# Kernel optimization log

Hardware: AMD Instinct MI355X
Metric: run time of the kernel (lower is better)

Reference implementation:

```python
"""Hybrid chunk-causal streaming-encoder block with parallel head groups (Hymba-style).

Each layer:
  n   = RMSNorm(x)
  z   = n @ w_in  (one combined input projection, columns partitioned between the
        multi-head latent attention group and the differential attention group)
  o_A = MLA(z_A)   16 heads, low-rank q / kv latents, decoupled shared rotary key
  o_B = DiffAttn(z_B) 8 heads, two softmax maps per head, learned lambda
  h   = x + concat(o_A, o_B) @ w_o
  out = h + SwiGLU(RMSNorm(h))
All attention is chunk-causal (CHUNK = 64): a query in chunk c sees keys of chunks <= c.

Inputs: x (BATCH, SEQ, D_MODEL) float32 and per-layer parameters stacked on a leading
DEPTH axis. Output: (BATCH, SEQ, D_MODEL).
"""
import math
import jax, jax.numpy as jnp
from jax import lax
import numpy as np

D_MODEL = 4096
BATCH = 1
SEQ = 8192
DEPTH = 1

CHUNK = 64
Q_BLOCK = 128
ROPE_THETA = 10000.0
EPS = 1e-6
MIX_WIDTH = D_MODEL
MLA_HEADS = 16
MLA_Q_LORA = 768
MLA_KV_LORA = 512
MLA_NOPE = 128
MLA_ROPE = 64
MLA_QK = MLA_NOPE + MLA_ROPE
MLA_V = 128
MLA_SCALE = 1.0 / math.sqrt(MLA_QK)
DIFF_HEADS = 8
DIFF_HEAD_DIM = 128
DIFF_V = 2 * DIFF_HEAD_DIM
DIFF_SCALE = 1.0 / math.sqrt(DIFF_HEAD_DIM)
DIFF_QK_COLS = 2 * DIFF_HEADS * DIFF_HEAD_DIM
DIFF_V_COLS = DIFF_HEADS * DIFF_V
IN_SIZES = (MLA_Q_LORA, MLA_KV_LORA, MLA_ROPE, DIFF_QK_COLS, DIFF_QK_COLS, DIFF_V_COLS)
D_IN = MLA_Q_LORA + MLA_KV_LORA + MLA_ROPE + 2 * DIFF_QK_COLS + DIFF_V_COLS
D_FF = -(-8 * D_MODEL // (3 * 256)) * 256


def _rms_norm(t, g):
    tf = t.astype(jnp.float32)
    y = tf * lax.rsqrt(jnp.mean(tf * tf, axis=-1, keepdims=True) + EPS)
    return (y * g.astype(jnp.float32)).astype(t.dtype)


def _rope(t, pos):
    half = t.shape[-1] // 2
    inv_freq = ROPE_THETA ** (-jnp.arange(half, dtype=jnp.float32) / half)
    ang = pos.astype(jnp.float32)[:, None] * inv_freq[None, :]
    cos = jnp.cos(ang)[:, None, :]
    sin = jnp.sin(ang)[:, None, :]
    tf = t.astype(jnp.float32)
    t1, t2 = tf[..., :half], tf[..., half:]
    return jnp.concatenate([t1 * cos - t2 * sin, t2 * cos + t1 * sin], axis=-1).astype(t.dtype)


def _to_blocks(t):
    b, s = t.shape[:2]
    return jnp.moveaxis(t.reshape((b, s // Q_BLOCK, Q_BLOCK) + t.shape[2:]), 1, 0)


def _from_blocks(o):
    o = jnp.moveaxis(o, 0, 1)
    return o.reshape((o.shape[0], o.shape[1] * o.shape[2]) + o.shape[3:])


def _chunk_softmax(s, blk):
    q_pos = blk * Q_BLOCK + jnp.arange(Q_BLOCK)
    k_pos = jnp.arange(s.shape[-1])
    allowed = (k_pos[None, :] // CHUNK) <= (q_pos[:, None] // CHUNK)
    s = jnp.where(allowed, s, jnp.finfo(jnp.float32).min)
    return jax.nn.softmax(s, axis=-1)


def _mla_attend(q, k, v):
    def body(args):
        qb, blk = args
        s = jnp.einsum('bqhd,bkhd->bhqk', qb, k, preferred_element_type=jnp.float32) * MLA_SCALE
        p = _chunk_softmax(s, blk)
        return jnp.einsum('bhqk,bkhd->bqhd', p.astype(v.dtype), v)
    nb = q.shape[1] // Q_BLOCK
    return _from_blocks(lax.map(body, (_to_blocks(q), jnp.arange(nb))))


def _diff_attend(q1, q2, k1, k2, v, lam):
    def body(args):
        qb1, qb2, blk = args
        s1 = jnp.einsum('bqhd,bkhd->bhqk', qb1, k1, preferred_element_type=jnp.float32) * DIFF_SCALE
        s2 = jnp.einsum('bqhd,bkhd->bhqk', qb2, k2, preferred_element_type=jnp.float32) * DIFF_SCALE
        p = _chunk_softmax(s1, blk) - lam * _chunk_softmax(s2, blk)
        return jnp.einsum('bhqk,bkhd->bqhd', p.astype(v.dtype), v)
    nb = q1.shape[1] // Q_BLOCK
    return _from_blocks(lax.map(body, (_to_blocks(q1), _to_blocks(q2), jnp.arange(nb))))


def setup_inputs(seed: int = 0) -> dict:
    key = jax.random.key(seed)
    ks = jax.random.split(key, 22)
    f32 = jnp.float32

    def w(k, fan_in, fan_out):
        return jax.random.normal(k, (DEPTH, fan_in, fan_out), f32) * fan_in ** -0.5

    def gain(k, n):
        return 1.0 + 0.02 * jax.random.normal(k, (DEPTH, n), f32)

    def lam_vec(k):
        return 0.1 * jax.random.normal(k, (DEPTH, DIFF_HEAD_DIM), f32)

    return {
        "x": jax.random.normal(ks[0], (BATCH, SEQ, D_MODEL), f32),
        "attn_norm_g": gain(ks[1], D_MODEL),
        "w_in": w(ks[2], D_MODEL, D_IN),
        "q_latent_norm_g": gain(ks[3], MLA_Q_LORA),
        "kv_latent_norm_g": gain(ks[4], MLA_KV_LORA),
        "w_uq": w(ks[5], MLA_Q_LORA, MLA_HEADS * MLA_QK),
        "w_ukv": w(ks[6], MLA_KV_LORA, MLA_HEADS * (MLA_NOPE + MLA_V)),
        "mla_q_norm_g": gain(ks[7], MLA_QK),
        "mla_k_norm_g": gain(ks[8], MLA_QK),
        "diff_q_norm_g": gain(ks[9], DIFF_HEAD_DIM),
        "diff_k_norm_g": gain(ks[10], DIFF_HEAD_DIM),
        "lambda_q1": lam_vec(ks[11]),
        "lambda_k1": lam_vec(ks[12]),
        "lambda_q2": lam_vec(ks[13]),
        "lambda_k2": lam_vec(ks[14]),
        "diff_subln_g": gain(ks[15], DIFF_V),
        "w_o": w(ks[16], MIX_WIDTH, D_MODEL),
        "ffn_norm_g": gain(ks[17], D_MODEL),
        "w_gate": w(ks[18], D_MODEL, D_FF),
        "w_up": w(ks[19], D_MODEL, D_FF),
        "w_down": w(ks[20], D_FF, D_MODEL),
    }


def reference(x, attn_norm_g, w_in, q_latent_norm_g, kv_latent_norm_g, w_uq, w_ukv,
              mla_q_norm_g, mla_k_norm_g, diff_q_norm_g, diff_k_norm_g,
              lambda_q1, lambda_k1, lambda_q2, lambda_k2, diff_subln_g, w_o,
              ffn_norm_g, w_gate, w_up, w_down):
    b, s, _ = x.shape
    pos = jnp.arange(s)
    split_idx = list(np.cumsum(IN_SIZES)[:-1])
    h = x
    for layer in range(DEPTH):
        lambda_init = 0.8 - 0.6 * math.exp(-0.3 * layer)
        n = _rms_norm(h, attn_norm_g[layer])
        z = n @ w_in[layer]
        c_q, c_kv, k_pe, dq, dk, dv = jnp.split(z, split_idx, axis=-1)

        q = (_rms_norm(c_q, q_latent_norm_g[layer]) @ w_uq[layer]).reshape(b, s, MLA_HEADS, MLA_QK)
        kv = (_rms_norm(c_kv, kv_latent_norm_g[layer]) @ w_ukv[layer]).reshape(b, s, MLA_HEADS, MLA_NOPE + MLA_V)
        k_nope, v_a = kv[..., :MLA_NOPE], kv[..., MLA_NOPE:]
        k_pe = jnp.broadcast_to(k_pe[:, :, None, :], (b, s, MLA_HEADS, MLA_ROPE))
        k = jnp.concatenate([k_nope, k_pe], axis=-1)
        q = _rms_norm(q, mla_q_norm_g[layer])
        k = _rms_norm(k, mla_k_norm_g[layer])
        q = jnp.concatenate([q[..., :MLA_NOPE], _rope(q[..., MLA_NOPE:], pos)], axis=-1)
        k = jnp.concatenate([k[..., :MLA_NOPE], _rope(k[..., MLA_NOPE:], pos)], axis=-1)
        o_a = _mla_attend(q, k, v_a).reshape(b, s, MLA_HEADS * MLA_V)

        dq = _rope(_rms_norm(dq.reshape(b, s, 2 * DIFF_HEADS, DIFF_HEAD_DIM), diff_q_norm_g[layer]), pos)
        dk = _rope(_rms_norm(dk.reshape(b, s, 2 * DIFF_HEADS, DIFF_HEAD_DIM), diff_k_norm_g[layer]), pos)
        dq = dq.reshape(b, s, DIFF_HEADS, 2, DIFF_HEAD_DIM)
        dk = dk.reshape(b, s, DIFF_HEADS, 2, DIFF_HEAD_DIM)
        dv = dv.reshape(b, s, DIFF_HEADS, DIFF_V)
        lam = (jnp.exp(jnp.sum(lambda_q1[layer].astype(jnp.float32) * lambda_k1[layer].astype(jnp.float32)))
               - jnp.exp(jnp.sum(lambda_q2[layer].astype(jnp.float32) * lambda_k2[layer].astype(jnp.float32)))
               + lambda_init)
        o_b = _diff_attend(dq[..., 0, :], dq[..., 1, :], dk[..., 0, :], dk[..., 1, :], dv, lam)
        o_b = (_rms_norm(o_b, diff_subln_g[layer]) * (1.0 - lambda_init)).reshape(b, s, DIFF_HEADS * DIFF_V)

        h = h + jnp.concatenate([o_a, o_b], axis=-1) @ w_o[layer]

        m = _rms_norm(h, ffn_norm_g[layer])
        h = h + (jax.nn.silu(m @ w_gate[layer]) * (m @ w_up[layer])) @ w_down[layer]
    return h
```

## Files before the change

### kernel.hip

```cpp
#include <hip/hip_runtime.h>
#include <hip/hip_cooperative_groups.h>
#include <cstdio>
#include <cstdint>
#include <cmath>
namespace cg = cooperative_groups;
namespace pg8 {
#define PG8_LAS __attribute__((address_space(3)))
typedef unsigned short bf16_t;
typedef short bf16x8 __attribute__((ext_vector_type(8)));
typedef float f32x4 __attribute__((ext_vector_type(4)));
typedef unsigned u32x4 __attribute__((ext_vector_type(4)));
constexpr int BM = 256, BK = 64, HALF = 128, HTB = HALF * BK * 2  , STAGE_BYTES = 8 * HTB, NXCD = 8, WGM = 8;

__host__ __device__ __forceinline__ int lds_byte(int r, int c) { const int st = (r >> 4) * 2 + (c >> 5), rr = r & 15, cc = c & 31, ob = rr * 64 + cc * 2; return st * 1024 + (ob ^ (((ob >> 9) & 1) << 5)); }
__host__ __device__ __forceinline__ void stage_rc(int b, int& R, int& C) { const int st = b / 1024, sb = b % 1024, swz = sb ^ (((sb >> 9) & 1) << 5); R = (st >> 1) * 16 + swz / 64; C = (st & 1) * 32 + (swz % 64) / 2; }
__host__ __device__ __forceinline__ int perm32(int rho) { const int n = rho >> 4, i = rho & 15; return 8 * (i >> 2) + 4 * n + (i & 3); }

struct Unit { int pm, pn; };
struct Gemm { const bf16_t* A; const bf16_t* Bt; int M, N, K; };

struct StaticOrder {
    int nM, nN, nwg, G, c;
    __host__ __device__ void init(int M, int N, int G_, int c_) { nM = M / BM; nN = N / BM; nwg = nM * nN; G = G_; c = c_; }
    __host__ __device__ bool next(int i, Unit& u) const {
// ... 149 lines not shown
struct EpiResF32 {
    static constexpr bool PERM = false, AFTER_DRAIN = false;
    const float* base; float* out; int ldc;
    __device__ __forceinline__ void operator()(const f32x4 (&acc)[2][2][4][2], const Unit& u, int wr, int wc, int fr, int fq) const {
        const int col0 = u.pn * BM + wc * 32 + 4 * fq;
#pragma unroll
        for (int ai = 0; ai < 2; ++ai)
#pragma unroll
            for (int m = 0; m < 4; ++m) { const int r = u.pm * BM + ai * HALF + wr * 64 + m * 16 + fr; const size_t off = (size_t)r * ldc + col0;
#pragma unroll
                for (int bj = 0; bj < 2; ++bj)
#pragma unroll
                    for (int n = 0; n < 2; ++n) { const f32x4 b = *(const f32x4*)(base + off + bj * HALF + n * 16); *(f32x4*)(out + off + bj * HALF + n * 16) = b + acc[ai][bj][m][n]; } }
    }
};
struct EpiHb {
    static constexpr bool PERM = true, AFTER_DRAIN = false;
    const float* base; bf16_t* hb; int ldc;
    __device__ __forceinline__ void operator()(const f32x4 (&acc)[2][2][4][2], const Unit& u, int wr, int wc, int fr, int fq) const {
        const int row0 = u.pm * BM + wr * 64 + fr, col0 = u.pn * BM + wc * 32 + 8 * fq;
#pragma unroll
        for (int ai = 0; ai < 2; ++ai)
#pragma unroll
            for (int m = 0; m < 4; ++m) { const size_t off = (size_t)(row0 + ai * HALF + m * 16) * ldc + col0;
#pragma unroll
                for (int bj = 0; bj < 2; ++bj) { const f32x4 h0 = *(const f32x4*)(base + off + bj * HALF) + acc[ai][bj][m][0], h1 = *(const f32x4*)(base + off + bj * HALF + 4) + acc[ai][bj][m][1];
                    u32x4 w; w.x = pk_bf16(h0[0], h0[1]); w.y = pk_bf16(h0[2], h0[3]); w.z = pk_bf16(h1[0], h1[1]); w.w = pk_bf16(h1[2], h1[3]);
                    *(u32x4*)(hb + off + bj * HALF) = w; } }
    }
};
struct EpiOutHb {
    static constexpr bool PERM = false, AFTER_DRAIN = false;
    const bf16_t* hb; float* out; int ldc;
    __device__ __forceinline__ void operator()(const f32x4 (&acc)[2][2][4][2], const Unit& u, int wr, int wc, int fr, int fq) const {
        typedef unsigned u32x2e __attribute__((ext_vector_type(2)));
        const int col0 = u.pn * BM + wc * 32 + 4 * fq;
#pragma unroll
        for (int ai = 0; ai < 2; ++ai)
#pragma unroll
            for (int m = 0; m < 4; ++m) { const int r = u.pm * BM + ai * HALF + wr * 64 + m * 16 + fr; const size_t off = (size_t)r * ldc + col0;
#pragma unroll
                for (int bj = 0; bj < 2; ++bj)
#pragma unroll
                    for (int n = 0; n < 2; ++n) { const u32x2e w = *(const u32x2e*)(hb + off + bj * HALF + n * 16);
                        const f32x4 b = {__uint_as_float(w.x << 16), __uint_as_float(w.x & 0xffff0000u), __uint_as_float(w.y << 16), __uint_as_float(w.y & 0xffff0000u)};
                        *(f32x4*)(out + off + bj * HALF + n * 16) = b + acc[ai][bj][m][n]; } }
    }
};
struct EpiSwiGLU {
    static constexpr bool PERM = true, AFTER_DRAIN = false;
    bf16_t* O; int ldc; const float* rowss; float invk, eps;
    __device__ __forceinline__ static float act(float g, float u) { return g * u * __builtin_amdgcn_rcpf(1.0f + __builtin_amdgcn_exp2f(-1.4426950408889634f * g)); }
    __device__ __forceinline__ void operator()(const f32x4 (&acc)[2][2][4][2], const Unit& u, int wr, int wc, int fr, int fq) const {
        const int row0 = u.pm * BM + wr * 64 + fr, col0 = u.pn * HALF + wc * 32 + 8 * fq;
        float rs[2][4];
#pragma unroll
        for (int ai = 0; ai < 2; ++ai)
#pragma unroll
            for (int m = 0; m < 4; ++m) rs[ai][m] = rowss[row0 + ai * HALF + m * 16];
#pragma unroll
        for (int ai = 0; ai < 2; ++ai)
#pragma unroll
            for (int m = 0; m < 4; ++m) { bf16_t* rowp = O + (size_t)(row0 + ai * HALF + m * 16) * ldc + col0;
                const float r1 = 1.0f / sqrtf(rs[ai][m] * invk + eps);
                const f32x4 g0 = acc[ai][0][m][0] * r1, g1 = acc[ai][0][m][1] * r1, u0 = acc[ai][1][m][0] * r1, u1 = acc[ai][1][m][1] * r1;
                u32x4 w; w.x = pk_bf16(act(g0[0], u0[0]), act(g0[1], u0[1])); w.y = pk_bf16(act(g0[2], u0[2]), act(g0[3], u0[3]));
                w.z = pk_bf16(act(g1[0], u1[0]), act(g1[1], u1[1])); w.w = pk_bf16(act(g1[2], u1[2]), act(g1[3], u1[3]));
                *(u32x4*)(rowp) = w; }
    }
};
}

#define GAS __attribute__((address_space(1)))
#define LAS __attribute__((address_space(3)))
typedef unsigned short bf16;
typedef unsigned u32x4 __attribute__((ext_vector_type(4)));
typedef unsigned u32x2 __attribute__((ext_vector_type(2)));
typedef float f32x4 __attribute__((ext_vector_type(4)));
typedef short bf16x8 __attribute__((ext_vector_type(8)));
typedef float f32x16 __attribute__((ext_vector_type(16)));
// ... 20 lines not shown
constexpr size_t WS_CKVN = WS_CQN + (size_t)SEQ * 768 * 2;
constexpr size_t WS_QRAW = WS_CKVN + (size_t)SEQ * 512 * 2;
constexpr size_t WS_KVRAW = WS_QRAW + (size_t)SEQ * 3072 * 2;
constexpr size_t WS_R1END = WS_KVRAW + (size_t)SEQ * 4096 * 2;
constexpr size_t WS_QA = WS_R1;
constexpr size_t WS_KA = WS_QA + (size_t)SEQ * 3072 * 2;
constexpr size_t WS_VAT = WS_KA + (size_t)SEQ * 3072 * 2;
static_assert(WS_VAT + (size_t)SEQ * 2048 * 2 <= WS_QRAW, "QA|KA|VAT overlay z|cqn|ckvn only");
constexpr size_t WS_OC = WS_QRAW;
constexpr size_t WS_ACT = WS_R1;
static_assert(WS_ACT + (size_t)SEQ * DFF * 2 <= WS_R1END, "act inside R1");
constexpr size_t WS_QD = WS_R1END;
constexpr size_t WS_KD = WS_QD + (size_t)SEQ * 2048 * 2;
constexpr size_t WS_VDT = WS_KD + (size_t)SEQ * 2048 * 2;
constexpr size_t WS_KPE = WS_VDT + (size_t)SEQ * 2048 * 2;
constexpr size_t WS_ROWSS = WS_KPE + (size_t)SEQ * 64 * 2;
constexpr size_t WS_END = WS_ROWSS + (size_t)SEQ * 4;

struct Args { const float* in[21]; float* out; unsigned char* ws; float invf[64]; int ph_lo, ph_hi; };
static_assert(sizeof(Args) == 21 * 8 + 8 + 8 + 256 + 8, "Args has no padding");

__device__ __forceinline__ float wave_sum(float v) {
#pragma unroll
    for (int o = 1; o < 64; o <<= 1) v += __shfl_xor(v, o);
    return v;
}
__device__ __forceinline__ float bflo(unsigned w) { return __uint_as_float(w << 16); }
__device__ __forceinline__ float bfhi(unsigned w) { return __uint_as_float(w & 0xffff0000u); }
__device__ __forceinline__ void unpack8(const u32x4 a, float (&v)[8]) {
    v[0] = bflo(a.x); v[1] = bfhi(a.x); v[2] = bflo(a.y); v[3] = bfhi(a.y); v[4] = bflo(a.z); v[5] = bfhi(a.z); v[6] = bflo(a.w); v[7] = bfhi(a.w);
}
__device__ __forceinline__ u32x4 pack8(const float (&v)[8]) {
// ... 14 lines not shown
#pragma unroll
        for (int i = 0; i < 8; ++i) t[i] = *(const f32x4*)(W + (size_t)(k0 + kq + 8 * i) * N + n0 + n4);
#pragma unroll
        for (int i = 0; i < 8; ++i) { LAS float* d = scr + (kq + 8 * i) * 33 + n4; d[0] = t[i].x; d[1] = t[i].y; d[2] = t[i].z; d[3] = t[i].w; }
    }
    asm volatile("s_waitcnt lgkmcnt(0)" ::: "memory");
    const int c = lane & 7;
    const int rbase = (mode == 0) ? n0 : (((n0 >> 7) << 8) + (n0 & 127) + (mode == 2 ? 128 : 0));
#pragma unroll
    for (int j = 0; j < 4; ++j) { const int n = (lane >> 3) + 8 * j; const LAS float* s = scr + (8 * c) * 33 + n;
        u32x4 o; o.x = pg8::pk_bf16(s[0 * 33], s[1 * 33]); o.y = pg8::pk_bf16(s[2 * 33], s[3 * 33]); o.z = pg8::pk_bf16(s[4 * 33], s[5 * 33]); o.w = pg8::pk_bf16(s[6 * 33], s[7 * 33]);
        *(u32x4*)(WT + (size_t)(rbase + n) * K + k0 + 8 * c) = o; }
    asm volatile("s_waitcnt lgkmcnt(0)" ::: "memory");
}
struct ItemRegs { f32x4 t[8]; };
__device__ __forceinline__ void item_load(ItemRegs& R, const float* W, int N, int item, int lane, const float* gk = nullptr) {
    const int nblk = N / 32, kb = item / nblk, nb = item % nblk, k0 = 64 * kb, n0 = 32 * nb, kq = lane >> 3, n4 = (lane & 7) * 4;
#pragma unroll
    for (int i = 0; i < 8; ++i) { R.t[i] = *(const f32x4*)(W + (size_t)(k0 + kq + 8 * i) * N + n0 + n4); if (gk) R.t[i] = R.t[i] * gk[k0 + kq + 8 * i]; }
}
__device__ __forceinline__ void item_store(const ItemRegs& R, int K, int N, bf16* WT, int mode, LAS float* scr, int item, int lane) {
    const int nblk = N / 32, kb = item / nblk, nb = item % nblk, k0 = 64 * kb, n0 = 32 * nb, kq = lane >> 3, n4 = (lane & 7) * 4;
#pragma unroll
    for (int i = 0; i < 8; ++i) { LAS float* d = scr + (kq + 8 * i) * 33 + n4; d[0] = R.t[i].x; d[1] = R.t[i].y; d[2] = R.t[i].z; d[3] = R.t[i].w; }
    asm volatile("s_waitcnt lgkmcnt(0)" ::: "memory");
    const int c = lane & 7;
    const int rbase = (mode == 0) ? n0 : (((n0 >> 7) << 8) + (n0 & 127) + (mode == 2 ? 128 : 0));
#pragma unroll
    for (int j = 0; j < 4; ++j) { const int n = (lane >> 3) + 8 * j; const LAS float* s = scr + (8 * c) * 33 + n;
        u32x4 o; o.x = pg8::pk_bf16(s[0 * 33], s[1 * 33]); o.y = pg8::pk_bf16(s[2 * 33], s[3 * 33]); o.z = pg8::pk_bf16(s[4 * 33], s[5 * 33]); o.w = pg8::pk_bf16(s[6 * 33], s[7 * 33]);
        *(u32x4*)(WT + (size_t)(rbase + n) * K + k0 + 8 * c) = o; }
    asm volatile("s_waitcnt lgkmcnt(0)" ::: "memory");
}
__device__ __forceinline__ void conv_stream(const float* W, int K, int N, bf16* WT, int mode, LAS float* scr, int begin, int end, int stride, int lane, const float* gk = nullptr) {
    if (begin >= end) return;
    ItemRegs r0, r1, r2; item_load(r0, W, N, begin, lane, gk); if (begin + stride < end) item_load(r1, W, N, begin + stride, lane, gk);
    for (int it = begin; it < end; it += stride) { const int it2 = it + 2 * stride; if (it2 < end) item_load(r2, W, N, it2, lane, gk); item_store(r0, K, N, WT, mode, scr, it, lane); r0 = r1; r1 = r2; }
}
__device__ __forceinline__ void rms_row_4096(const float* xrow, const float* g, bf16* orow, int lane) {
    const f32x4* xr = (const f32x4*)xrow + lane; f32x4 v[16]; float s = 0.f;
#pragma unroll
    for (int j = 0; j < 16; ++j) { v[j] = xr[64 * j]; s += (v[j].x * v[j].x + v[j].y * v[j].y) + (v[j].z * v[j].z + v[j].w * v[j].w); }
    const float rstd = 1.0f / sqrtf(wave_sum(s) * (1.f / 4096.f) + EPS);
    const f32x4* gr = (const f32x4*)g + lane; u32x2* o8 = (u32x2*)orow + lane;
#pragma unroll
    for (int j = 0; j < 16; ++j) { const f32x4 gg = gr[64 * j]; u32x2 w; w.x = pg8::pk_bf16(v[j].x * rstd * gg.x, v[j].y * rstd * gg.y); w.y = pg8::pk_bf16(v[j].z * rstd * gg.z, v[j].w * rstd * gg.w); o8[64 * j] = w; }
}
#define RLX_AGENT __ATOMIC_RELAXED, __HIP_MEMORY_SCOPE_AGENT
#define XB_TMO      128
#define XB_XCNT(j)  (256  + 64 * (j))
#define XB_XSUB(j)  (1280 + 64 * (j))
#define XB_XGEN(j)  (2304 + 64 * (j))
// ... 250 lines not shown
        { const float p0 = __builtin_amdgcn_exp2f(s[12]), p1 = __builtin_amdgcn_exp2f(s[13]), p2 = __builtin_amdgcn_exp2f(s[14]), p3 = __builtin_amdgcn_exp2f(s[15]); la += p0 + p2; lb += p1 + p3; w1.z = pg8::pk_bf16(p0, p1); w1.w = pg8::pk_bf16(p2, p3); }
        lsum += la + lb;
        const bf16x8 pb0 = __builtin_bit_cast(bf16x8, w0), pb1 = __builtin_bit_cast(bf16x8, w1);
        ATT_SB();
#pragma unroll
        for (int e = ND; e < TOT; ++e) {
            if (e + PD < TOT) f[kb][e + PD] = frag_load<ND_A, ND_B>(kA, kB, vt, e + PD, kb, r32, xk, xv);
            else if (kb == 0) f[1][e + PD - TOT] = frag_load<ND_A, ND_B>(kA, kB, vt, e + PD - TOT, 1, r32, xk, xv);
            const int db = (e - ND) >> 1;
            o[db] = __builtin_amdgcn_mfma_f32_32x32x16_bf16(f[kb][e], ((e - ND) & 1) ? pb1 : pb0, o[db], 0, 0, 0);
            ATT_SB();
        }
    }
}

template <int ND_A, int ND_B, int NDB>
__device__ __forceinline__ void tile_compute_simple(const LAS unsigned char* kA, const LAS unsigned char* kB, const LAS unsigned char* vt, const bf16x8* qf, f32x16* o, float& lsum, int r32, int hi) {
    static_assert(ND_B == 0, "simple form: one K region");
    const int xk = (r32 & 15) ^ hi, xv = ((r32 >> 1) & 7) ^ hi;
#pragma unroll
    for (int kb = 0; kb < 2; ++kb) {
        f32x16 s = {0.f, 0.f, 0.f, 0.f, 0.f, 0.f, 0.f, 0.f, 0.f, 0.f, 0.f, 0.f, 0.f, 0.f, 0.f, 0.f};
        const LAS unsigned char* ka = kA + (32 * kb + r32) * 256;
        bf16x8 a = *(const LAS bf16x8*)(ka + ((0 ^ xk) << 4));
#pragma unroll
        for (int d0 = 0; d0 < ND_A; ++d0) { bf16x8 an = a; if (d0 + 1 < ND_A) an = *(const LAS bf16x8*)(ka + (((2 * (d0 + 1)) ^ xk) << 4));
            s = __builtin_amdgcn_mfma_f32_32x32x16_bf16(a, qf[d0], s, 0, 0, 0); a = an; __builtin_amdgcn_sched_barrier(0); }
        const LAS unsigned char* vr = vt + r32 * 128;
        bf16x8 v0 = *(const LAS bf16x8*)(vr + (((4 * kb) ^ xv) << 4)), v1 = *(const LAS bf16x8*)(vr + (((4 * kb + 2) ^ xv) << 4));
        float p[16];
// ... 53 lines not shown
    const int r32 = lane & 31, hi = lane >> 5; const unsigned lds0 = (unsigned)(uintptr_t)lds;
    const int row = 256 * qb + 32 * wave + r32, cw = 4 * qb + (wave >> 1), NT = 4 * qb + 4;
    const char* Kb = (const char*)(KA + h * 192); const char* Vb = (const char*)(VAT + (size_t)h * 128 * SEQ);
    mla_stage(Kb, Vb, 0, lds0, wave, lane);
    bf16x8 qf[12];
#pragma unroll
    for (int d0 = 0; d0 < 12; ++d0) qf[d0] = *(const bf16x8*)(QA + (size_t)row * 3072 + h * 192 + 16 * d0 + 8 * hi);
#pragma unroll
    for (int d0 = 0; d0 < 12; ++d0) asm volatile("" : "+v"(qf[d0]));
    f32x16 o[4];
#pragma unroll
    for (int db = 0; db < 4; ++db)
#pragma unroll
        for (int r = 0; r < 16; ++r) o[db][r] = 0.f;
    float lsum = 0.f;
    for (int t = 0; t < NT; ++t) {
        ATT_WAIT_BAR();
        const LAS unsigned char* sb = lds + (t & 1) * MLA_STAGE; int r32o = r32; asm volatile("" : "+v"(r32o));
        bf16x8 fp[2];
        if (t <= cw) { fp[0] = frag_load<8, 4>(sb, sb + 16384, sb + 24576, 0, 0, r32o, (r32o & 15) ^ hi, ((r32o >> 1) & 7) ^ hi); fp[1] = frag_load<8, 4>(sb, sb + 16384, sb + 24576, 1, 0, r32o, (r32o & 15) ^ hi, ((r32o >> 1) & 7) ^ hi); }
        if (t + 1 < NT) mla_stage(Kb, Vb, t + 1, lds0 + ((t + 1) & 1) * MLA_STAGE, wave, lane);
        if (t <= cw) tile_compute<8, 4, 4, 2>(fp, sb, sb + 16384, sb + 24576, qf, o, lsum, r32o, hi);
    }
    lsum += __shfl_xor(lsum, 32);
    const float inv = 1.0f / lsum;
    bf16* orow = OC + (size_t)row * 4096 + h * 128;
#pragma unroll
    for (int db = 0; db < 4; ++db)
#pragma unroll
        for (int g4 = 0; g4 < 4; ++g4) { u32x2 w; w.x = pg8::pk_bf16(o[db][4 * g4] * inv, o[db][4 * g4 + 1] * inv); w.y = pg8::pk_bf16(o[db][4 * g4 + 2] * inv, o[db][4 * g4 + 3] * inv);
            *(u32x2*)(orow + 32 * db + 8 * g4 + 4 * hi) = w; }
    ATT_WAIT_BAR();
}

__device__ __forceinline__ void diff_unit(int h, int j, float lam, const bf16* QD, const bf16* KD, const bf16* VDT, const float* gsub, bf16* OC, LAS unsigned char* lds, int wave, int lane) {
    const int r32 = lane & 31, hi = lane >> 5, m = wave >> 2, qs = wave & 3; const unsigned lds0 = (unsigned)(uintptr_t)lds;
    const int row = 128 * j + 32 * qs + r32, cw = 2 * j + (qs >> 1), NT = 2 * j + 2;
    const char* Kb = (const char*)(KD + (h * 2) * 128); const char* Vb = (const char*)(VDT + (size_t)h * 256 * SEQ);
// ... 73 lines not shown
    if (tid < 2) bst[tid] = 0u;
    __syncthreads();
    XcdBarrier bar; bar.bar = (unsigned*)(ws + WS_BAR); bar.x = 0; bar.st = bst;
    const bool t0 = (tid == 0);
    if (hi - lo > 1) bar = xcd_barrier_post((unsigned*)(ws + WS_BAR), bst, t0);
#define SEAM(k) do { if (IN(k) && IN((k) + 1)) { if ((k) == 0) grid.sync(); else xcd_barrier(bar, t0); } } while (0)
    bf16* XN = (bf16*)(ws + WS_XN);

    if (IN(0)) REPS(0) {
        LAS float* scr = (LAS float*)(lds + wave * 16384);
        const int gw = vcu * NWAVES + wave, NGW = G * NWAVES;
        const int ng1 = (G >= 64) ? NG1 : 0, nd8 = (G >= 64) ? ND8 : 0, nu3 = (G >= 64) ? NU3 : 0, wo0 = (G >= 64) ? 0 : I_O;
        {
            int base = 0;
#define P0_STREAM(W_, K_, N_, WT_, MODE_, FIRST_, CNT_) do { const int b_ = ((gw - base) % NGW + NGW) % NGW; \
                conv_stream(W_, K_, N_, WT_, MODE_, scr, (FIRST_) + b_, (FIRST_) + (CNT_), NGW, lane, ((MODE_) != 0) ? A.in[17] : nullptr); base += (CNT_); } while (0)
            P0_STREAM(A.in[2], DM, DIN, (bf16*)(ws + WS_WIN), 0, 0, I_IN);
            P0_STREAM(A.in[5], 768, 3072, (bf16*)(ws + WS_WUQ), 0, 0, I_UQ);
            P0_STREAM(A.in[6], 512, 4096, (bf16*)(ws + WS_WUKV), 0, 0, I_UKV);
            P0_STREAM(A.in[16], DM, DM, (bf16*)(ws + WS_WO), 0, 0, wo0);
            P0_STREAM(A.in[18], DM, DFF, (bf16*)(ws + WS_WGU), 1, ng1, I_G - ng1);
            P0_STREAM(A.in[19], DM, DFF, (bf16*)(ws + WS_WGU), 2, nu3, I_G - nu3);
            P0_STREAM(A.in[20], DFF, DM, (bf16*)(ws + WS_WDN), 0, nd8, I_D - nd8);
#undef P0_STREAM
        }
        { u32x4* pz = (u32x4*)(ws + WS_WIN + (size_t)DIN * DM * 2); const int n16 = (ZLD - DIN) * DM * 2 / 16; const u32x4 z4 = {0u, 0u, 0u, 0u};
            for (int i = vcu * 512 + tid; i < n16; i += G * 512) pz[i] = z4; }
        for (int mrow = gw; mrow < SEQ; mrow += NGW) rms_row_4096(A.in[0] + (size_t)mrow * DM, A.in[1], XN + (size_t)mrow * DM, lane);
        { float* rowss = (float*)(ws + WS_ROWSS); for (int i = vcu * 512 + tid; i < SEQ; i += G * 512) rowss[i] = 0.f; }
    }
    SEAM(0);
    if (IN(1)) REPS(1) {
        const int spare = (G >= 64) ? SPARE1 : 0, Gg = G - spare;
        if (bx < Gg) {
            pg8::Gemm g{XN, (const bf16*)(ws + WS_WIN), SEQ, ZLD, DM}; pg8::StaticOrder S; S.init(SEQ, ZLD, Gg, bx);
            pg8::EpiBf16S E{(bf16*)(ws + WS_Z), ZLD};
            pg8::gemm_phase<pg8::EpiBf16S, pg8::StaticOrder, true, true>(lds, g, S, E, tid);
        } else {
            LAS float* scr = (LAS float*)(lds + wave * 16384);
            const int sw = (bx - Gg) * NWAVES + wave, ns = spare * NWAVES;
            conv_stream(A.in[16], DM, DM, (bf16*)(ws + WS_WO), 0, scr, sw, I_O, ns, lane);
            conv_stream(A.in[18], DM, DFF, (bf16*)(ws + WS_WGU), 1, scr, sw, NG1, ns, lane, A.in[17]);
        }
    }
    SEAM(1);
    if (IN(2)) REPS(2) p2_phase(A, lds, vcu, G, tid, wave, lane);
    SEAM(2);
    if (IN(3)) REPS(3) {
        { pg8::Gemm g{(const bf16*)(ws + WS_CQN), (const bf16*)(ws + WS_WUQ), SEQ, 3072, 768}; pg8::StaticOrder S; S.init(SEQ, 3072, G, G - 1 - bx);
          pg8::EpiBf16S E{(bf16*)(ws + WS_QRAW), 3072};
          pg8::gemm_phase<pg8::EpiBf16S, pg8::StaticOrder, true, true>(lds, g, S, E, tid); }
        { pg8::Gemm g{(const bf16*)(ws + WS_CKVN), (const bf16*)(ws + WS_WUKV), SEQ, 4096, 512}; pg8::StaticOrder S; S.init(SEQ, 4096, G, bx);
          pg8::EpiBf16S E{(bf16*)(ws + WS_KVRAW), 4096};
          pg8::gemm_phase<pg8::EpiBf16S, pg8::StaticOrder, true, true>(lds, g, S, E, tid); }
        if (G >= 64 && bx < G / 2)
            conv_stream(A.in[19], DM, DFF, (bf16*)(ws + WS_WGU), 2, (LAS float*)(lds + wave * 16384), bx * NWAVES + wave, NU3, (G / 2) * NWAVES, lane, A.in[17]);
    }
    SEAM(3);
    if (IN(4)) REPS(4) p4_phase(A, lds, vcu, G, tid, wave, lane);
    SEAM(4);
    if (IN(5)) {
        float lam;
        { const float* q1 = A.in[11]; const float* k1 = A.in[12]; const float* q2 = A.in[13]; const float* k2 = A.in[14];
          const float s1 = wave_sum(q1[lane] * k1[lane] + q1[lane + 64] * k1[lane + 64]), s2 = wave_sum(q2[lane] * k2[lane] + q2[lane + 64] * k2[lane + 64]);
          lam = __uint_as_float(__builtin_amdgcn_readfirstlane(__float_as_uint(expf(s1) - expf(s2) + LAMBDA_INIT))); }
        const bf16* QA = (const bf16*)(ws + WS_QA); const bf16* KA = (const bf16*)(ws + WS_KA); const bf16* VAT = (const bf16*)(ws + WS_VAT);
        const bf16* QD = (const bf16*)(ws + WS_QD); const bf16* KD = (const bf16*)(ws + WS_KD); const bf16* VDT = (const bf16*)(ws + WS_VDT);
        bf16* OC = (bf16*)(ws + WS_OC);
        REPS(5) for (int p = vcu; p < 256; p += G) {
            { const int h = p >> 5, s = p & 31; att::diff_unit(h, 63 - s, lam, QD, KD, VDT, A.in[15], OC, lds, wave, lane); att::diff_unit(h, s, lam, QD, KD, VDT, A.in[15], OC, lds, wave, lane); }
            { const int h = p >> 4, s = p & 15; att::mla_unit(h, 31 - s, QA, KA, VAT, OC, lds, wave, lane); att::mla_unit(h, s, QA, KA, VAT, OC, lds, wave, lane); }
        }
    }
    SEAM(5);
    if (IN(6)) REPS(6) {
        pg8::Gemm g{(const bf16*)(ws + WS_OC), (const bf16*)(ws + WS_WO), SEQ, DM, DM}; pg8::StaticOrder S; S.init(SEQ, DM, G, bx);
        pg8::EpiHb E{A.in[0], XN, DM};
        pg8::gemm_phase<pg8::EpiHb, pg8::StaticOrder, true, true>(lds, g, S, E, wave * 64 + fresh_lane());
    }
    SEAM(6);
    if (IN(7)) {
        const int gw = vcu * NWAVES + wave, NGW = G * NWAVES, lf = fresh_lane(); float* rowss = (float*)(ws + WS_ROWSS);
        for (int mrow = gw; mrow < SEQ; mrow += NGW) { const u32x4* p = (const u32x4*)(XN + (size_t)mrow * DM) + lf; float sq = 0.f;
#pragma unroll
            for (int j = 0; j < 8; ++j) { float v[8]; unpack8(p[64 * j], v);
#pragma unroll
                for (int e = 0; e < 8; ++e) sq += v[e] * v[e]; }
            sq = wave_sum(sq); if (lf == 0) rowss[mrow] = sq; }
    }
    SEAM(7);
    if (IN(8)) REPS(8) {
        const int spare = (G >= 64) ? SPARE8 : 0, Gg = G - spare;
        if (bx < Gg) {
            pg8::Gemm g{XN, (const bf16*)(ws + WS_WGU), SEQ, 2 * DFF, DM}; pg8::StaticOrder S; S.init(SEQ, 2 * DFF, Gg, bx);
            pg8::EpiSwiGLU E{(bf16*)(ws + WS_ACT), DFF, (const float*)(ws + WS_ROWSS), 1.0f / DM, EPS};
            pg8::gemm_phase<pg8::EpiSwiGLU, pg8::StaticOrder, true, true>(lds, g, S, E, wave * 64 + fresh_lane());
        } else {
            LAS float* scr = (LAS float*)(lds + wave * 16384);
            conv_stream(A.in[20], DFF, DM, (bf16*)(ws + WS_WDN), 0, scr, (bx - Gg) * NWAVES + wave, ND8, spare * NWAVES, fresh_lane());
        }
    }
    SEAM(8);
    if (IN(9)) REPS(9) {
        pg8::Gemm g{(const bf16*)(ws + WS_ACT), (const bf16*)(ws + WS_WDN), SEQ, DM, DFF}; pg8::StaticOrder S; S.init(SEQ, DM, G, bx);
        pg8::EpiOutHb E{XN, A.out, DM};
        pg8::gemm_phase<pg8::EpiOutHb, pg8::StaticOrder, true, true>(lds, g, S, E, wave * 64 + fresh_lane());
    }
#undef IN
#undef SEAM
}

#ifndef MK_PER_PHASE
#define MK_PER_PHASE 0
#endif
constexpr int N_PHASES = 10;
extern "C" void kernel_launch(void* const* d_in, const int* in_sizes, int n_in, void* d_out, int out_size, void* d_ws, size_t ws_size, hipStream_t stream) {
    static int grid = 0;
    if (grid == 0) {
        if (n_in != 21 || in_sizes[0] != SEQ * DM || out_size != SEQ * DM || ws_size < WS_END) { fprintf(stderr, "kernel_launch: unexpected shapes / workspace (n_in %d, ws %zu, need %zu)\n", n_in, ws_size, (size_t)WS_END); grid = -1; return; }
        int dev = 0, cus = 0, per_cu = 0;
        if (hipGetDevice(&dev) != hipSuccess || hipDeviceGetAttribute(&cus, hipDeviceAttributeMultiprocessorCount, dev) != hipSuccess) { grid = -1; return; }
// ... 24 lines not shown
```

Before: 3.592 ms.

## Restore fp32 residual FFN norm path and software-pipeline MLA tile fragment loads

Two unrelated changes. First, the deferred-RMSNorm trick is dropped. The FFN norm gain is no longer folded into the converted gate/up weights, and the row-sum-of-squares side buffer and its epilogue scaling are removed. The residual is now written in fp32 to the output, with an explicit RMSNorm pass into XN and an fp32 residual-add epilogue on the down projection. Second, the MLA attention tile loop is replaced by a two-buffer unrolled body with precomputed LDS fragment addresses and a configurable prefetch distance, which overlaps LDS fragment reads with MFMA issue. The first change adds fp32 traffic and a full norm pass in exchange for simpler and more accurate numerics. The second is meant to hide LDS latency in attention.

Result: no change. 3.579 ms (-0.4%).

```diff
diff --git a/kernel.hip b/kernel.hip
--- a/kernel.hip
+++ b/kernel.hip
@@ -187,56 +187,17 @@
                     for (int n = 0; n < 2; ++n) { const f32x4 b = *(const f32x4*)(base + off + bj * HALF + n * 16); *(f32x4*)(out + off + bj * HALF + n * 16) = b + acc[ai][bj][m][n]; } }
     }
 };
-struct EpiHb {
-    static constexpr bool PERM = true, AFTER_DRAIN = false;
-    const float* base; bf16_t* hb; int ldc;
-    __device__ __forceinline__ void operator()(const f32x4 (&acc)[2][2][4][2], const Unit& u, int wr, int wc, int fr, int fq) const {
-        const int row0 = u.pm * BM + wr * 64 + fr, col0 = u.pn * BM + wc * 32 + 8 * fq;
-#pragma unroll
-        for (int ai = 0; ai < 2; ++ai)
-#pragma unroll
-            for (int m = 0; m < 4; ++m) { const size_t off = (size_t)(row0 + ai * HALF + m * 16) * ldc + col0;
-#pragma unroll
-                for (int bj = 0; bj < 2; ++bj) { const f32x4 h0 = *(const f32x4*)(base + off + bj * HALF) + acc[ai][bj][m][0], h1 = *(const f32x4*)(base + off + bj * HALF + 4) + acc[ai][bj][m][1];
-                    u32x4 w; w.x = pk_bf16(h0[0], h0[1]); w.y = pk_bf16(h0[2], h0[3]); w.z = pk_bf16(h1[0], h1[1]); w.w = pk_bf16(h1[2], h1[3]);
-                    *(u32x4*)(hb + off + bj * HALF) = w; } }
-    }
-};
-struct EpiOutHb {
-    static constexpr bool PERM = false, AFTER_DRAIN = false;
-    const bf16_t* hb; float* out; int ldc;
-    __device__ __forceinline__ void operator()(const f32x4 (&acc)[2][2][4][2], const Unit& u, int wr, int wc, int fr, int fq) const {
-        typedef unsigned u32x2e __attribute__((ext_vector_type(2)));
-        const int col0 = u.pn * BM + wc * 32 + 4 * fq;
-#pragma unroll
-        for (int ai = 0; ai < 2; ++ai)
-#pragma unroll
-            for (int m = 0; m < 4; ++m) { const int r = u.pm * BM + ai * HALF + wr * 64 + m * 16 + fr; const size_t off = (size_t)r * ldc + col0;
-#pragma unroll
-                for (int bj = 0; bj < 2; ++bj)
-#pragma unroll
-                    for (int n = 0; n < 2; ++n) { const u32x2e w = *(const u32x2e*)(hb + off + bj * HALF + n * 16);
-                        const f32x4 b = {__uint_as_float(w.x << 16), __uint_as_float(w.x & 0xffff0000u), __uint_as_float(w.y << 16), __uint_as_float(w.y & 0xffff0000u)};
-                        *(f32x4*)(out + off + bj * HALF + n * 16) = b + acc[ai][bj][m][n]; } }
-    }
-};
 struct EpiSwiGLU {
     static constexpr bool PERM = true, AFTER_DRAIN = false;
-    bf16_t* O; int ldc; const float* rowss; float invk, eps;
+    bf16_t* O; int ldc;
     __device__ __forceinline__ static float act(float g, float u) { return g * u * __builtin_amdgcn_rcpf(1.0f + __builtin_amdgcn_exp2f(-1.4426950408889634f * g)); }
     __device__ __forceinline__ void operator()(const f32x4 (&acc)[2][2][4][2], const Unit& u, int wr, int wc, int fr, int fq) const {
         const int row0 = u.pm * BM + wr * 64 + fr, col0 = u.pn * HALF + wc * 32 + 8 * fq;
-        float rs[2][4];
 #pragma unroll
         for (int ai = 0; ai < 2; ++ai)
 #pragma unroll
-            for (int m = 0; m < 4; ++m) rs[ai][m] = rowss[row0 + ai * HALF + m * 16];
-#pragma unroll
-        for (int ai = 0; ai < 2; ++ai)
-#pragma unroll
             for (int m = 0; m < 4; ++m) { bf16_t* rowp = O + (size_t)(row0 + ai * HALF + m * 16) * ldc + col0;
-                const float r1 = 1.0f / sqrtf(rs[ai][m] * invk + eps);
-                const f32x4 g0 = acc[ai][0][m][0] * r1, g1 = acc[ai][0][m][1] * r1, u0 = acc[ai][1][m][0] * r1, u1 = acc[ai][1][m][1] * r1;
+                const f32x4 g0 = acc[ai][0][m][0], g1 = acc[ai][0][m][1], u0 = acc[ai][1][m][0], u1 = acc[ai][1][m][1];
                 u32x4 w; w.x = pk_bf16(act(g0[0], u0[0]), act(g0[1], u0[1])); w.y = pk_bf16(act(g0[2], u0[2]), act(g0[3], u0[3]));
                 w.z = pk_bf16(act(g1[0], u1[0]), act(g1[1], u1[1])); w.w = pk_bf16(act(g1[2], u1[2]), act(g1[3], u1[3]));
                 *(u32x4*)(rowp) = w; }
@@ -287,8 +248,7 @@
 constexpr size_t WS_KD = WS_QD + (size_t)SEQ * 2048 * 2;
 constexpr size_t WS_VDT = WS_KD + (size_t)SEQ * 2048 * 2;
 constexpr size_t WS_KPE = WS_VDT + (size_t)SEQ * 2048 * 2;
-constexpr size_t WS_ROWSS = WS_KPE + (size_t)SEQ * 64 * 2;
-constexpr size_t WS_END = WS_ROWSS + (size_t)SEQ * 4;
+constexpr size_t WS_END = WS_KPE + (size_t)SEQ * 64 * 2;
 
 struct Args { const float* in[21]; float* out; unsigned char* ws; float invf[64]; int ph_lo, ph_hi; };
 static_assert(sizeof(Args) == 21 * 8 + 8 + 8 + 256 + 8, "Args has no padding");
@@ -333,10 +293,10 @@
     asm volatile("s_waitcnt lgkmcnt(0)" ::: "memory");
 }
 struct ItemRegs { f32x4 t[8]; };
-__device__ __forceinline__ void item_load(ItemRegs& R, const float* W, int N, int item, int lane, const float* gk = nullptr) {
+__device__ __forceinline__ void item_load(ItemRegs& R, const float* W, int N, int item, int lane) {
     const int nblk = N / 32, kb = item / nblk, nb = item % nblk, k0 = 64 * kb, n0 = 32 * nb, kq = lane >> 3, n4 = (lane & 7) * 4;
 #pragma unroll
-    for (int i = 0; i < 8; ++i) { R.t[i] = *(const f32x4*)(W + (size_t)(k0 + kq + 8 * i) * N + n0 + n4); if (gk) R.t[i] = R.t[i] * gk[k0 + kq + 8 * i]; }
+    for (int i = 0; i < 8; ++i) R.t[i] = *(const f32x4*)(W + (size_t)(k0 + kq + 8 * i) * N + n0 + n4);
 }
 __device__ __forceinline__ void item_store(const ItemRegs& R, int K, int N, bf16* WT, int mode, LAS float* scr, int item, int lane) {
     const int nblk = N / 32, kb = item / nblk, nb = item % nblk, k0 = 64 * kb, n0 = 32 * nb, kq = lane >> 3, n4 = (lane & 7) * 4;
@@ -351,10 +311,10 @@
         *(u32x4*)(WT + (size_t)(rbase + n) * K + k0 + 8 * c) = o; }
     asm volatile("s_waitcnt lgkmcnt(0)" ::: "memory");
 }
-__device__ __forceinline__ void conv_stream(const float* W, int K, int N, bf16* WT, int mode, LAS float* scr, int begin, int end, int stride, int lane, const float* gk = nullptr) {
+__device__ __forceinline__ void conv_stream(const float* W, int K, int N, bf16* WT, int mode, LAS float* scr, int begin, int end, int stride, int lane) {
     if (begin >= end) return;
-    ItemRegs r0, r1, r2; item_load(r0, W, N, begin, lane, gk); if (begin + stride < end) item_load(r1, W, N, begin + stride, lane, gk);
-    for (int it = begin; it < end; it += stride) { const int it2 = it + 2 * stride; if (it2 < end) item_load(r2, W, N, it2, lane, gk); item_store(r0, K, N, WT, mode, scr, it, lane); r0 = r1; r1 = r2; }
+    ItemRegs r0, r1, r2; item_load(r0, W, N, begin, lane); if (begin + stride < end) item_load(r1, W, N, begin + stride, lane);
+    for (int it = begin; it < end; it += stride) { const int it2 = it + 2 * stride; if (it2 < end) item_load(r2, W, N, it2, lane); item_store(r0, K, N, WT, mode, scr, it, lane); r0 = r1; r1 = r2; }
 }
 __device__ __forceinline__ void rms_row_4096(const float* xrow, const float* g, bf16* orow, int lane) {
     const f32x4* xr = (const f32x4*)xrow + lane; f32x4 v[16]; float s = 0.f;
@@ -635,6 +595,49 @@
     }
 }
 
+#ifndef MLA_PD
+#define MLA_PD 4
+#endif
+template <int BUF>
+__device__ __forceinline__ bf16x8 mla_frag(const LAS unsigned char* const (&ka)[12], const LAS unsigned char* const (&va)[4], int e, int kb) {
+    if (e < 8) return *(const LAS bf16x8*)(ka[e] + BUF * 40960 + kb * 8192);
+    if (e < 12) return *(const LAS bf16x8*)(ka[e] + BUF * 40960 + kb * 4096);
+    return *(const LAS bf16x8*)(va[2 * kb + ((e - 12) & 1)] + BUF * 40960 + ((e - 12) >> 1) * 4096);
+}
+template <int BUF>
+__device__ __forceinline__ void mla_tile(const bf16x8 (&fpre)[MLA_PD], const LAS unsigned char* const (&ka)[12], const LAS unsigned char* const (&va)[4], const bf16x8* qf, f32x16* o, float& lsum) {
+    constexpr int ND = 12, TOT = 20, PD = MLA_PD;
+    bf16x8 f[2][TOT + PD];
+#pragma unroll
+    for (int i = 0; i < PD; ++i) f[0][i] = fpre[i];
+#pragma unroll
+    for (int kb = 0; kb < 2; ++kb) {
+        f32x16 s = {0.f, 0.f, 0.f, 0.f, 0.f, 0.f, 0.f, 0.f, 0.f, 0.f, 0.f, 0.f, 0.f, 0.f, 0.f, 0.f};
+#pragma unroll
+        for (int e = 0; e < ND; ++e) {
+            f[kb][e + PD] = mla_frag<BUF>(ka, va, e + PD, kb);
+            s = __builtin_amdgcn_mfma_f32_32x32x16_bf16(f[kb][e], qf[e], s, 0, 0, 0);
+            ATT_SB();
+        }
+        float la = 0.f, lb = 0.f; u32x4 w0, w1;
+        { const float p0 = __builtin_amdgcn_exp2f(s[0]), p1 = __builtin_amdgcn_exp2f(s[1]), p2 = __builtin_amdgcn_exp2f(s[2]), p3 = __builtin_amdgcn_exp2f(s[3]); la += p0 + p2; lb += p1 + p3; w0.x = pg8::pk_bf16(p0, p1); w0.y = pg8::pk_bf16(p2, p3); }
+        { const float p0 = __builtin_amdgcn_exp2f(s[4]), p1 = __builtin_amdgcn_exp2f(s[5]), p2 = __builtin_amdgcn_exp2f(s[6]), p3 = __builtin_amdgcn_exp2f(s[7]); la += p0 + p2; lb += p1 + p3; w0.z = pg8::pk_bf16(p0, p1); w0.w = pg8::pk_bf16(p2, p3); }
+        { const float p0 = __builtin_amdgcn_exp2f(s[8]), p1 = __builtin_amdgcn_exp2f(s[9]), p2 = __builtin_amdgcn_exp2f(s[10]), p3 = __builtin_amdgcn_exp2f(s[11]); la += p0 + p2; lb += p1 + p3; w1.x = pg8::pk_bf16(p0, p1); w1.y = pg8::pk_bf16(p2, p3); }
+        { const float p0 = __builtin_amdgcn_exp2f(s[12]), p1 = __builtin_amdgcn_exp2f(s[13]), p2 = __builtin_amdgcn_exp2f(s[14]), p3 = __builtin_amdgcn_exp2f(s[15]); la += p0 + p2; lb += p1 + p3; w1.z = pg8::pk_bf16(p0, p1); w1.w = pg8::pk_bf16(p2, p3); }
+        lsum += la + lb;
+        const bf16x8 pb0 = __builtin_bit_cast(bf16x8, w0), pb1 = __builtin_bit_cast(bf16x8, w1);
+        ATT_SB();
+#pragma unroll
+        for (int e = ND; e < TOT; ++e) {
+            if (e + PD < TOT) f[kb][e + PD] = mla_frag<BUF>(ka, va, e + PD, kb);
+            else if (kb == 0) f[1][e + PD - TOT] = mla_frag<BUF>(ka, va, e + PD - TOT, 1);
+            const int db = (e - ND) >> 1;
+            o[db] = __builtin_amdgcn_mfma_f32_32x32x16_bf16(f[kb][e], ((e - ND) & 1) ? pb1 : pb0, o[db], 0, 0, 0);
+            ATT_SB();
+        }
+    }
+}
+
 template <int ND_A, int ND_B, int NDB>
 __device__ __forceinline__ void tile_compute_simple(const LAS unsigned char* kA, const LAS unsigned char* kB, const LAS unsigned char* vt, const bf16x8* qf, f32x16* o, float& lsum, int r32, int hi) {
     static_assert(ND_B == 0, "simple form: one K region");
@@ -718,14 +721,20 @@
 #pragma unroll
         for (int r = 0; r < 16; ++r) o[db][r] = 0.f;
     float lsum = 0.f;
-    for (int t = 0; t < NT; ++t) {
-        ATT_WAIT_BAR();
-        const LAS unsigned char* sb = lds + (t & 1) * MLA_STAGE; int r32o = r32; asm volatile("" : "+v"(r32o));
-        bf16x8 fp[2];
-        if (t <= cw) { fp[0] = frag_load<8, 4>(sb, sb + 16384, sb + 24576, 0, 0, r32o, (r32o & 15) ^ hi, ((r32o >> 1) & 7) ^ hi); fp[1] = frag_load<8, 4>(sb, sb + 16384, sb + 24576, 1, 0, r32o, (r32o & 15) ^ hi, ((r32o >> 1) & 7) ^ hi); }
-        if (t + 1 < NT) mla_stage(Kb, Vb, t + 1, lds0 + ((t + 1) & 1) * MLA_STAGE, wave, lane);
-        if (t <= cw) tile_compute<8, 4, 4, 2>(fp, sb, sb + 16384, sb + 24576, qf, o, lsum, r32o, hi);
-    }
+    const LAS unsigned char* ka[12]; const LAS unsigned char* va[4];
+    { const int xk = (r32 & 15) ^ hi, xv = ((r32 >> 1) & 7) ^ hi;
+#pragma unroll
+      for (int d0 = 0; d0 < 8; ++d0) ka[d0] = lds + r32 * 256 + (((2 * d0) ^ xk) << 4);
+#pragma unroll
+      for (int d0 = 0; d0 < 4; ++d0) ka[8 + d0] = lds + 16384 + r32 * 128 + (((2 * d0) ^ xv) << 4);
+#pragma unroll
+      for (int i = 0; i < 4; ++i) va[i] = lds + 24576 + r32 * 128 + (((4 * (i >> 1) + 2 * (i & 1)) ^ xv) << 4); }
+#define MLA_BODY(BUF_, T_) do { const int t_ = (T_); ATT_WAIT_BAR(); bf16x8 fp[MLA_PD]; \
+        if (t_ <= cw) { _Pragma("unroll") for (int i_ = 0; i_ < MLA_PD; ++i_) fp[i_] = mla_frag<BUF_>(ka, va, i_, 0); } \
+        if (t_ + 1 < NT) mla_stage(Kb, Vb, t_ + 1, lds0 + (1 - (BUF_)) * MLA_STAGE, wave, lane); \
+        if (t_ <= cw) mla_tile<BUF_>(fp, ka, va, qf, o, lsum); } while (0)
+    for (int t = 0; t < NT; t += 2) { MLA_BODY(0, t); MLA_BODY(1, t + 1); }
+#undef MLA_BODY
     lsum += __shfl_xor(lsum, 32);
     const float inv = 1.0f / lsum;
     bf16* orow = OC + (size_t)row * 4096 + h * 128;
@@ -829,7 +838,7 @@
         {
             int base = 0;
 #define P0_STREAM(W_, K_, N_, WT_, MODE_, FIRST_, CNT_) do { const int b_ = ((gw - base) % NGW + NGW) % NGW; \
-                conv_stream(W_, K_, N_, WT_, MODE_, scr, (FIRST_) + b_, (FIRST_) + (CNT_), NGW, lane, ((MODE_) != 0) ? A.in[17] : nullptr); base += (CNT_); } while (0)
+                conv_stream(W_, K_, N_, WT_, MODE_, scr, (FIRST_) + b_, (FIRST_) + (CNT_), NGW, lane); base += (CNT_); } while (0)
             P0_STREAM(A.in[2], DM, DIN, (bf16*)(ws + WS_WIN), 0, 0, I_IN);
             P0_STREAM(A.in[5], 768, 3072, (bf16*)(ws + WS_WUQ), 0, 0, I_UQ);
             P0_STREAM(A.in[6], 512, 4096, (bf16*)(ws + WS_WUKV), 0, 0, I_UKV);
@@ -842,7 +851,6 @@
         { u32x4* pz = (u32x4*)(ws + WS_WIN + (size_t)DIN * DM * 2); const int n16 = (ZLD - DIN) * DM * 2 / 16; const u32x4 z4 = {0u, 0u, 0u, 0u};
             for (int i = vcu * 512 + tid; i < n16; i += G * 512) pz[i] = z4; }
         for (int mrow = gw; mrow < SEQ; mrow += NGW) rms_row_4096(A.in[0] + (size_t)mrow * DM, A.in[1], XN + (size_t)mrow * DM, lane);
-        { float* rowss = (float*)(ws + WS_ROWSS); for (int i = vcu * 512 + tid; i < SEQ; i += G * 512) rowss[i] = 0.f; }
     }
     SEAM(0);
     if (IN(1)) REPS(1) {
@@ -855,7 +863,7 @@
             LAS float* scr = (LAS float*)(lds + wave * 16384);
             const int sw = (bx - Gg) * NWAVES + wave, ns = spare * NWAVES;
             conv_stream(A.in[16], DM, DM, (bf16*)(ws + WS_WO), 0, scr, sw, I_O, ns, lane);
-            conv_stream(A.in[18], DM, DFF, (bf16*)(ws + WS_WGU), 1, scr, sw, NG1, ns, lane, A.in[17]);
+            conv_stream(A.in[18], DM, DFF, (bf16*)(ws + WS_WGU), 1, scr, sw, NG1, ns, lane);
         }
     }
     SEAM(1);
@@ -869,7 +877,7 @@
           pg8::EpiBf16S E{(bf16*)(ws + WS_KVRAW), 4096};
           pg8::gemm_phase<pg8::EpiBf16S, pg8::StaticOrder, true, true>(lds, g, S, E, tid); }
         if (G >= 64 && bx < G / 2)
-            conv_stream(A.in[19], DM, DFF, (bf16*)(ws + WS_WGU), 2, (LAS float*)(lds + wave * 16384), bx * NWAVES + wave, NU3, (G / 2) * NWAVES, lane, A.in[17]);
+            conv_stream(A.in[19], DM, DFF, (bf16*)(ws + WS_WGU), 2, (LAS float*)(lds + wave * 16384), bx * NWAVES + wave, NU3, (G / 2) * NWAVES, lane);
     }
     SEAM(3);
     if (IN(4)) REPS(4) p4_phase(A, lds, vcu, G, tid, wave, lane);
@@ -890,25 +898,20 @@
     SEAM(5);
     if (IN(6)) REPS(6) {
         pg8::Gemm g{(const bf16*)(ws + WS_OC), (const bf16*)(ws + WS_WO), SEQ, DM, DM}; pg8::StaticOrder S; S.init(SEQ, DM, G, bx);
-        pg8::EpiHb E{A.in[0], XN, DM};
-        pg8::gemm_phase<pg8::EpiHb, pg8::StaticOrder, true, true>(lds, g, S, E, wave * 64 + fresh_lane());
+        pg8::EpiResF32 E{A.in[0], A.out, DM};
+        pg8::gemm_phase<pg8::EpiResF32, pg8::StaticOrder, true, true>(lds, g, S, E, wave * 64 + fresh_lane());
     }
     SEAM(6);
-    if (IN(7)) {
-        const int gw = vcu * NWAVES + wave, NGW = G * NWAVES, lf = fresh_lane(); float* rowss = (float*)(ws + WS_ROWSS);
-        for (int mrow = gw; mrow < SEQ; mrow += NGW) { const u32x4* p = (const u32x4*)(XN + (size_t)mrow * DM) + lf; float sq = 0.f;
-#pragma unroll
-            for (int j = 0; j < 8; ++j) { float v[8]; unpack8(p[64 * j], v);
-#pragma unroll
-                for (int e = 0; e < 8; ++e) sq += v[e] * v[e]; }
-            sq = wave_sum(sq); if (lf == 0) rowss[mrow] = sq; }
+    if (IN(7)) REPS(7) {
+        const int gw = vcu * NWAVES + wave, NGW = G * NWAVES;
+        for (int mrow = gw; mrow < SEQ; mrow += NGW) rms_row_4096(A.out + (size_t)mrow * DM, A.in[17], XN + (size_t)mrow * DM, fresh_lane());
     }
     SEAM(7);
     if (IN(8)) REPS(8) {
         const int spare = (G >= 64) ? SPARE8 : 0, Gg = G - spare;
         if (bx < Gg) {
             pg8::Gemm g{XN, (const bf16*)(ws + WS_WGU), SEQ, 2 * DFF, DM}; pg8::StaticOrder S; S.init(SEQ, 2 * DFF, Gg, bx);
-            pg8::EpiSwiGLU E{(bf16*)(ws + WS_ACT), DFF, (const float*)(ws + WS_ROWSS), 1.0f / DM, EPS};
+            pg8::EpiSwiGLU E{(bf16*)(ws + WS_ACT), DFF};
             pg8::gemm_phase<pg8::EpiSwiGLU, pg8::StaticOrder, true, true>(lds, g, S, E, wave * 64 + fresh_lane());
         } else {
             LAS float* scr = (LAS float*)(lds + wave * 16384);
@@ -918,8 +921,8 @@
     SEAM(8);
     if (IN(9)) REPS(9) {
         pg8::Gemm g{(const bf16*)(ws + WS_ACT), (const bf16*)(ws + WS_WDN), SEQ, DM, DFF}; pg8::StaticOrder S; S.init(SEQ, DM, G, bx);
-        pg8::EpiOutHb E{XN, A.out, DM};
-        pg8::gemm_phase<pg8::EpiOutHb, pg8::StaticOrder, true, true>(lds, g, S, E, wave * 64 + fresh_lane());
+        pg8::EpiResF32 E{A.out, A.out, DM};
+        pg8::gemm_phase<pg8::EpiResF32, pg8::StaticOrder, true, true>(lds, g, S, E, wave * 64 + fresh_lane());
     }
 #undef IN
 #undef SEAM
```
